# Performance work log

Measured on AMD Instinct MI355X. Metric: run time of the kernel, lower is better.

## Reference

```python
"""One inference step of a hybrid diffusion / flow-matching backbone (context-as-prefix, adaLN).

Each of the DEPTH layers runs three token mixers in parallel on the same RMS-normalised,
adaLN-modulated input, all fed by ONE combined input projection:
  A) 2-D neighbourhood attention over the latent grid (8 heads x 64) with a learned per-head
     relative-position bias; latent queries additionally attend to ALL context keys in the same softmax.
  B) multi-scale pooling mixer (4 channel groups, centred mean windows 2/4/8/16, minus token).
  C) Conformer convolution module (GLU -> depthwise conv width 31 -> LayerNorm -> swish).
Each branch is projected to D_MODEL, merged with per-channel sigmoid gates (from the input), then one
output projection; gated residual; then a SwiGLU FFN sub-layer; one final RMSNorm.
Context tokens use c_ctx for modulation and only see context tokens; latent tokens use c.

Inputs:
  x_prompt (BATCH, SEQ, D_MODEL)        context tokens of new requests (group i)
  x_sample (DEC_BATCH, DEC_SEQ, D_MODEL) noisy latent tokens (group ii), grid width GRID_W
  cache_k, cache_v (DEC_BATCH, DEPTH, PAST_LEN, NA_HEADS, NA_HEAD_DIM) cached context keys / values
  c (DEC_BATCH, D_MODEL) conditioning vectors; c_ctx (D_MODEL,) learned context conditioning
  followed by the per-layer weights (stacked over DEPTH) and final_g.
Output tuple:
  (y_prompt (BATCH, SEQ, D_MODEL),
   y_sample (DEC_BATCH, DEC_SEQ, D_MODEL),
   new_k (BATCH, DEPTH, SEQ, NA_HEADS, NA_HEAD_DIM),
   new_v (BATCH, DEPTH, SEQ, NA_HEADS, NA_HEAD_DIM))
"""
import jax, jax.numpy as jnp
from jax import lax
import numpy as np

D_MODEL = 1024
BATCH = 16
SEQ = 256
DEPTH = 4
DEC_BATCH = 2
DEC_SEQ = 1024
PAST_LEN = 256

GRID_W = 64
NA_HEADS = 8
NA_HEAD_DIM = D_MODEL // 16
NA_WIDTH = NA_HEADS * NA_HEAD_DIM
NA_KH = 8
NA_KW = 16
POOL_WINDOWS = (2, 4, 8, 16)
POOL_GROUPS = 4
POOL_WIDTH = D_MODEL // 4
POOL_GROUP_DIM = POOL_WIDTH // POOL_GROUPS
CONV_WIDTH = D_MODEL // 4
CONV_K = 31
N_BRANCH = 3
N_IN = 3 * NA_WIDTH + POOL_WIDTH + 2 * CONV_WIDTH + N_BRANCH * D_MODEL
FFN_HIDDEN = ((8 * D_MODEL + 3 * 256 - 1) // (3 * 256)) * 256
N_MOD = 6
EPS = 1e-6
NEG_INF = -1e30


def _rmsnorm(x, g):
    xf = x.astype(jnp.float32)
    y = xf * lax.rsqrt(jnp.mean(xf * xf, axis=-1, keepdims=True) + EPS)
    return (y * g.astype(jnp.float32)).astype(x.dtype)


def _layernorm(x, g, b):
    xf = x.astype(jnp.float32)
    mu = jnp.mean(xf, axis=-1, keepdims=True)
    xc = xf - mu
    y = xc * lax.rsqrt(jnp.mean(xc * xc, axis=-1, keepdims=True) + EPS)
    return (y * g.astype(jnp.float32) + b.astype(jnp.float32)).astype(x.dtype)


def _modulation(cond, w_mod, b_mod):
    m = jax.nn.silu(cond) @ w_mod + b_mod
    return jnp.split(m[:, None, :], N_MOD, axis=-1)


def _split_in(u):
    B, L, _ = u.shape
    bounds = np.cumsum([NA_WIDTH, NA_WIDTH, NA_WIDTH, POOL_WIDTH, 2 * CONV_WIDTH]).tolist()
    q, k, v, p_in, c_in, g_in = jnp.split(u, bounds, axis=-1)
    shp = (B, L, NA_HEADS, NA_HEAD_DIM)
    return q.reshape(shp), k.reshape(shp), v.reshape(shp), p_in, c_in, g_in


def _context_attention(q, k, v):
    B, L, H, dh = q.shape
    s = jnp.einsum('bqhd,bkhd->bhqk', q, k).astype(jnp.float32) * (dh ** -0.5)
    p = jax.nn.softmax(s, axis=-1).astype(v.dtype)
    return jnp.einsum('bhqk,bkhd->bqhd', p, v).reshape(B, L, H * dh)


def _neighbourhood_attention(q, k, v, k_ctx, v_ctx, rpb):
    B, L, H, dh = q.shape
    rows = L // GRID_W
    kh = min(NA_KH, rows)
    r = jnp.arange(rows)
    row_start = jnp.clip(r - kh // 2, 0, rows - kh)
    row_idx = row_start[:, None] + jnp.arange(kh)[None, :]
    c = jnp.arange(GRID_W)
    col_start = jnp.clip(c - NA_KW // 2, 0, GRID_W - NA_KW)
    col_in = (c[None, :] >= col_start[:, None]) & (c[None, :] < col_start[:, None] + NA_KW)
    qg = q.reshape(B, rows, GRID_W, H, dh)
    kg = k.reshape(B, rows, GRID_W, H, dh)[:, row_idx]
    vg = v.reshape(B, rows, GRID_W, H, dh)[:, row_idx]
    scale = dh ** -0.5
    s_loc = jnp.einsum('brqhd,brjkhd->bhrqjk', qg, kg).astype(jnp.float32) * scale
    ri = (row_idx - r[:, None]) + NA_KH - 1
    ci = jnp.clip(c[None, :] - c[:, None], -(NA_KW - 1), NA_KW - 1) + NA_KW - 1
    bias = rpb[:, ri[:, None, :, None], ci[None, :, None, :]]
    s_loc = jnp.where(col_in[None, None, None, :, None, :],
                      s_loc + bias[None].astype(jnp.float32), NEG_INF)
    s_ctx = jnp.einsum('brqhd,bchd->bhrqc', qg, k_ctx).astype(jnp.float32) * scale
    n_loc = kh * GRID_W
    s = jnp.concatenate([s_loc.reshape(B, H, rows, GRID_W, n_loc), s_ctx], axis=-1)
    p = jax.nn.softmax(s, axis=-1)
    p_loc = p[..., :n_loc].reshape(B, H, rows, GRID_W, kh, GRID_W).astype(v.dtype)
    p_ctx = p[..., n_loc:].astype(v.dtype)
    o = (jnp.einsum('bhrqjk,brjkhd->brqhd', p_loc, vg)
         + jnp.einsum('bhrqc,bchd->brqhd', p_ctx, v_ctx))
    return o.reshape(B, L, H * dh)


def _pool_mixer(p_in, w_pool, pool_scale):
    B, L, C = p_in.shape
    pf = p_in.astype(jnp.float32)
    cs = jnp.concatenate([jnp.zeros((B, 1, C), jnp.float32), lax.cumsum(pf, axis=1)], axis=1)
    t = jnp.arange(L)
    outs = []
    for g, w in enumerate(POOL_WINDOWS):
        lo = jnp.clip(t - w // 2, 0, L)
        hi = jnp.clip(t - w // 2 + w, 0, L)
        seg = cs[:, :, g * POOL_GROUP_DIM:(g + 1) * POOL_GROUP_DIM]
        cnt = (hi - lo).astype(jnp.float32)[None, :, None]
        outs.append((seg[:, hi] - seg[:, lo]) / cnt)
    pooled = (jnp.concatenate(outs, axis=-1) - pf).astype(p_in.dtype)
    y = jnp.einsum('blgc,gcd->blgd', pooled.reshape(B, L, POOL_GROUPS, POOL_GROUP_DIM), w_pool)
    return y.reshape(B, L, POOL_WIDTH) * pool_scale


def _conv_mixer(c_in, w_dw, b_dw, conv_norm_g, conv_norm_b):
    a, g = jnp.split(c_in, 2, axis=-1)
    h = a * jax.nn.sigmoid(g)
    h = lax.conv_general_dilated(h, w_dw[:, None, :], window_strides=(1,),
                                 padding=[(CONV_K // 2, CONV_K // 2)],
                                 dimension_numbers=('NWC', 'WIO', 'NWC'),
                                 feature_group_count=CONV_WIDTH) + b_dw
    h = _layernorm(h, conv_norm_g, conv_norm_b)
    return jax.nn.silu(h)


def _layer(x, mod, k_ctx, v_ctx, norm1_g, norm2_g, w_in, b_gate, rpb, w_oa, w_pool, pool_scale,
           w_ob, w_dw, b_dw, conv_norm_g, conv_norm_b, w_oc, w_out, w_gu, w_down):
    shift1, scale1, gate1, shift2, scale2, gate2 = mod
    B, L, D = x.shape
    h = _rmsnorm(x, norm1_g) * (1 + scale1) + shift1
    u = h @ w_in
    q, k, v, p_in, c_in, g_in = _split_in(u)
    if k_ctx is None:
        y_a = _context_attention(q, k, v)
        kv_out = (k, v)
    else:
        y_a = _neighbourhood_attention(q, k, v, k_ctx, v_ctx, rpb)
        kv_out = None
    y_a = y_a @ w_oa
    y_b = _pool_mixer(p_in, w_pool, pool_scale) @ w_ob
    y_c = _conv_mixer(c_in, w_dw, b_dw, conv_norm_g, conv_norm_b) @ w_oc
    gates = jax.nn.sigmoid(g_in + b_gate).reshape(B, L, N_BRANCH, D)
    merged = gates[:, :, 0] * y_a + gates[:, :, 1] * y_b + gates[:, :, 2] * y_c
    x = x + gate1 * (merged @ w_out)
    h2 = _rmsnorm(x, norm2_g) * (1 + scale2) + shift2
    a, b = jnp.split(h2 @ w_gu, 2, axis=-1)
    x = x + gate2 * ((jax.nn.silu(a) * b) @ w_down)
    return x, kv_out


def setup_inputs(seed: int = 0) -> dict:
    key = jax.random.key(seed)
    ks = jax.random.split(key, 32)

    def nrm(k, shape, scale):
        return scale * jax.random.normal(k, shape, jnp.float32)

    D = D_MODEL
    kv_shape = (DEC_BATCH, DEPTH, PAST_LEN, NA_HEADS, NA_HEAD_DIM)
    return {
        "x_prompt": nrm(ks[0], (BATCH, SEQ, D), 1.0),
        "x_sample": nrm(ks[1], (DEC_BATCH, DEC_SEQ, D), 1.0),
        "cache_k": nrm(ks[2], kv_shape, 1.0),
        "cache_v": nrm(ks[3], kv_shape, 1.0),
        "c": nrm(ks[4], (DEC_BATCH, D), 1.0),
        "c_ctx": nrm(ks[5], (D,), 1.0),
        "w_mod": nrm(ks[6], (DEPTH, D, N_MOD * D), 0.5 * D ** -0.5),
        "b_mod": nrm(ks[7], (DEPTH, N_MOD * D), 0.02),
        "norm1_g": 1.0 + nrm(ks[8], (DEPTH, D), 0.05),
        "norm2_g": 1.0 + nrm(ks[9], (DEPTH, D), 0.05),
        "w_in": nrm(ks[10], (DEPTH, D, N_IN), D ** -0.5),
        "b_gate": nrm(ks[11], (DEPTH, N_BRANCH * D), 0.02),
        "rpb": nrm(ks[12], (DEPTH, NA_HEADS, 2 * NA_KH - 1, 2 * NA_KW - 1), 0.1),
        "w_oa": nrm(ks[13], (DEPTH, NA_WIDTH, D), NA_WIDTH ** -0.5),
        "w_pool": nrm(ks[14], (DEPTH, POOL_GROUPS, POOL_GROUP_DIM, POOL_GROUP_DIM), POOL_GROUP_DIM ** -0.5),
        "pool_scale": 1.0 + nrm(ks[15], (DEPTH, POOL_WIDTH), 0.05),
        "w_ob": nrm(ks[16], (DEPTH, POOL_WIDTH, D), POOL_WIDTH ** -0.5),
        "w_dw": nrm(ks[17], (DEPTH, CONV_K, CONV_WIDTH), CONV_K ** -0.5),
        "b_dw": nrm(ks[18], (DEPTH, CONV_WIDTH), 0.02),
        "conv_norm_g": 1.0 + nrm(ks[19], (DEPTH, CONV_WIDTH), 0.05),
        "conv_norm_b": nrm(ks[20], (DEPTH, CONV_WIDTH), 0.02),
        "w_oc": nrm(ks[21], (DEPTH, CONV_WIDTH, D), CONV_WIDTH ** -0.5),
        "w_out": nrm(ks[22], (DEPTH, D, D), D ** -0.5),
        "w_gu": nrm(ks[23], (DEPTH, D, 2 * FFN_HIDDEN), D ** -0.5),
        "w_down": nrm(ks[24], (DEPTH, FFN_HIDDEN, D), FFN_HIDDEN ** -0.5),
        "final_g": 1.0 + nrm(ks[25], (D,), 0.05),
    }


def reference(x_prompt, x_sample, cache_k, cache_v, c, c_ctx, w_mod, b_mod, norm1_g, norm2_g,
              w_in, b_gate, rpb, w_oa, w_pool, pool_scale, w_ob, w_dw, b_dw, conv_norm_g,
              conv_norm_b, w_oc, w_out, w_gu, w_down, final_g):
    xp = x_prompt
    xs = x_sample
    ks_out, vs_out = [], []
    for l in range(DEPTH):
        prm = dict(norm1_g=norm1_g[l], norm2_g=norm2_g[l], w_in=w_in[l], b_gate=b_gate[l],
                   rpb=rpb[l], w_oa=w_oa[l], w_pool=w_pool[l], pool_scale=pool_scale[l],
                   w_ob=w_ob[l], w_dw=w_dw[l], b_dw=b_dw[l], conv_norm_g=conv_norm_g[l],
                   conv_norm_b=conv_norm_b[l], w_oc=w_oc[l], w_out=w_out[l], w_gu=w_gu[l],
                   w_down=w_down[l])
        mod_ctx = _modulation(c_ctx[None, :], w_mod[l], b_mod[l])
        mod_lat = _modulation(c, w_mod[l], b_mod[l])
        xp, kv = _layer(xp, mod_ctx, None, None, **prm)
        xs, _ = _layer(xs, mod_lat, cache_k[:, l], cache_v[:, l], **prm)
        ks_out.append(kv[0])
        vs_out.append(kv[1])
    y_prompt = _rmsnorm(xp, final_g)
    y_sample = _rmsnorm(xs, final_g)
    new_k = jnp.stack(ks_out, axis=1)
    new_v = jnp.stack(vs_out, axis=1)
    return (y_prompt, y_sample, new_k, new_v)
```

## Files before the change

kernel.hip:

```cpp
#include <hip/hip_runtime.h>
#include <cstdio>
#include <cstdint>

#ifndef MK_PER_PHASE
#define MK_PER_PHASE 0
#endif

#ifndef MK_REPEAT
#define MK_REPEAT 0
#endif
#define MK_REPS(bit) ((MK_REPEAT >> (bit)) & 1 ? 2 : 1)
#ifndef MK_VAR
#define MK_VAR 0
#endif

constexpr int D = 1024, MP = 4096, MS = 2048, M = MP + MS, DEPTH = 4;
constexpr int NIN = 5376, FFN = 2816, NGU = 2 * FFN, NMOD = 6 * D;
constexpr int NAW = 512, PW = 256, CW = 256, CONVK = 31;
constexpr float EPS = 1e-6f;
constexpr float LOG2E = 1.4426950408889634f;
constexpr float QSCALE = 0.125f * LOG2E;

constexpr size_t MiB = 1u << 20;
constexpr size_t WS_CTL = 0, CTL_ZERO_BYTES = 5 * MiB / 4;
constexpr int CW_BAR = 4096;
constexpr int CF_MODRAW = 16384;
constexpr int CF_C1 = CF_MODRAW + DEPTH * 3 * NMOD;
constexpr int CF_C2 = CF_C1 + DEPTH * 3 * NIN;
constexpr int CF_RSS = CF_C2 + DEPTH * 3 * NGU;
constexpr int CF_END = CF_RSS + 9 * M;
static_assert((size_t)CF_END * 4 <= CTL_ZERO_BYTES, "control region");
constexpr size_t WS_MODT = 2 * MiB;
constexpr size_t WS_WIN = 4 * MiB;
constexpr size_t WS_WGU = 46 * MiB;
constexpr size_t WS_WDN = 90 * MiB;
constexpr size_t WS_WBR = 112 * MiB;
constexpr size_t WS_WOUT = 120 * MiB;
constexpr size_t WS_X = 128 * MiB;
constexpr size_t WS_XG = 152 * MiB;
constexpr size_t WS_Q = 164 * MiB, WS_K = 170 * MiB;
constexpr size_t WS_VT = 176 * MiB;
constexpr size_t WS_KC = 182 * MiB;
constexpr size_t WS_VTC = 184 * MiB;
constexpr size_t WS_PIN = 186 * MiB;
constexpr size_t WS_CIN = 189 * MiB;
constexpr size_t WS_G = 195 * MiB;
constexpr size_t WS_ABR = 231 * MiB;
constexpr size_t WS_MF = 243 * MiB;
constexpr size_t WS_MB = 267 * MiB;
constexpr size_t WS_ACT = 279 * MiB;
constexpr size_t WS_END = 312 * MiB;
constexpr size_t VT_SAMPLE_OFF = (size_t)16 * 8 * 64 * 256;

constexpr size_t OUT_Y = 0, OUT_K = (size_t)M * D, OUT_V = OUT_K + (size_t)16 * DEPTH * 256 * 512;

#define GAS __attribute__((address_space(1)))
#define LAS __attribute__((address_space(3)))
typedef unsigned short bf16_t;
typedef short bf16x8 __attribute__((ext_vector_type(8)));
typedef float f32x4 __attribute__((ext_vector_type(4)));
typedef float f32x2 __attribute__((ext_vector_type(2)));
typedef float f32x16 __attribute__((ext_vector_type(16)));
typedef unsigned u32x4 __attribute__((ext_vector_type(4)));
typedef unsigned u32x2 __attribute__((ext_vector_type(2)));
typedef __bf16 bf16x2_t __attribute__((ext_vector_type(2)));
#define LDS_WAIT() asm volatile("s_waitcnt lgkmcnt(0)" ::: "memory")

__device__ __forceinline__ unsigned pk2(float lo, float hi) { f32x2 v = {lo, hi}; bf16x2_t b = __builtin_convertvector(v, bf16x2_t); return __builtin_bit_cast(unsigned, b); }
__device__ __forceinline__ u32x4 pk8(f32x4 a, f32x4 b) { u32x4 w; w.x = pk2(a[0], a[1]); w.y = pk2(a[2], a[3]); w.z = pk2(b[0], b[1]); w.w = pk2(b[2], b[3]); return w; }
__device__ __forceinline__ float bf_lo(unsigned w) { return __uint_as_float(w << 16); }
__device__ __forceinline__ float bf_hi(unsigned w) { return __uint_as_float(w & 0xffff0000u); }
__device__ __forceinline__ float sigmoidf_(float x) { return __builtin_amdgcn_rcpf(1.0f + __builtin_amdgcn_exp2f(-LOG2E * x)); }
__device__ __forceinline__ float wave_sum(float v) {
#pragma unroll
    for (int o = 1; o < 64; o <<= 1) v += __shfl_xor(v, o);
    return v;
}
__device__ __forceinline__ int pos_of_key(int t) { return (t & ~12) | ((t & 4) << 1) | ((t & 8) >> 1); }
__device__ __forceinline__ int mod_row_of_pm(int pm) { return pm < 16 ? 0 : 1 + ((pm - 16) >> 2); }

namespace pg8 {
constexpr int BM = 256, BK = 64, HALF = 128, HTB = HALF * BK * 2  , STAGE_BYTES = 8 * HTB, NXCD = 8, WGM = 4;
__host__ __device__ __forceinline__ int lds_byte(int r, int c) { return r * 128 + ((((c >> 3) ^ (r >> 1)) & 7) << 4) + (c & 7) * 2; }
__host__ __device__ __forceinline__ void stage_rc(int b, int& R, int& C) { R = b >> 7; C = (((b >> 4) ^ (R >> 1)) & 7) * 8; }
__host__ __device__ __forceinline__ int perm32(int rho) { const int n = rho >> 4, i = rho & 15; return 8 * (i >> 2) + 4 * n + (i & 3); }

struct Unit { int pm, pn, k0, nt, kind, half; };
struct Gemm { const bf16_t* A; const bf16_t* Bt; int lda, ldb; };

struct TileOrder {
    int nM, nN, nwg, G, c, nt;
    __device__ void init(int M_, int N_, int K_, int G_, int c_) { nM = M_ / BM; nN = N_ / BM; nwg = nM * nN; G = G_; c = c_; nt = K_ / BK; }
    __device__ bool next(int i, Unit& u) const {
        const long L = (long)i * G + c; if (L >= nwg) return false;
        int wgid = (int)L; { const int q = nwg / NXCD, r = nwg % NXCD, xcd = wgid % NXCD, off = wgid / NXCD; wgid = (xcd < r ? xcd * (q + 1) : r * (q + 1) + (xcd - r) * q) + off; }
        const int nig = WGM * nN, gid = wgid / nig, fm = gid * WGM, gsz = (nM - fm) < WGM ? (nM - fm) : WGM;
        u.pm = fm + ((wgid % nig) % gsz); u.pn = (wgid % nig) / gsz; u.k0 = 0; u.nt = nt; u.kind = 0; u.half = 0; return true;
    }
};
struct TileOrderGU {
    TileOrder base;
    __device__ void init(int M_, int N_, int K_, int G_, int c_) { base.init(M_, N_, K_, G_, c_); }
    __device__ bool next(int i, Unit& u) const {
        if (i < 2) return base.next(i, u);
        if (i > 2 || base.c >= 32 || base.G != 256) { if (base.G == 256) return false; return base.next(i, u); }
        const int c = base.c, xcd = c & 7, off = 64 + ((c >> 3) & 1);
        const int wgid = xcd * 66 + off;
        const int nig = WGM * base.nN, gid = wgid / nig, fm = gid * WGM, gsz = (base.nM - fm) < WGM ? (base.nM - fm) : WGM;
        u.pm = fm + ((wgid % nig) % gsz); u.pn = (wgid % nig) / gsz; u.k0 = 0; u.nt = base.nt; u.kind = 0; u.half = 1 + (c >> 4); return true;
    }
};
struct PanelOrder {
    int c, nseg, ka, na, kb, nb, kc, nc;
    __device__ bool next(int i, Unit& u) const {
        if (c >= 96 || i >= nseg) return false;
        const int T = (c & 7) * 12 + (c >> 3);
        u.pm = T >> 2; u.pn = T & 3; u.k0 = i == 0 ? ka : (i == 1 ? kb : kc); u.nt = i == 0 ? na : (i == 1 ? nb : nc); u.kind = i; u.half = 0; return true;
    }
};

template <class Epi, class Sched>
__device__ __forceinline__ void gemm_phase(LAS unsigned char* lds, const Gemm g, const Sched& S, const Epi& E) {
    int tid = threadIdx.x; asm volatile("" : "+v"(tid));
    const int wid = __builtin_amdgcn_readfirstlane(tid >> 6), lane = tid & 63, wr = wid >> 2, wc = wid & 3, fr = lane & 15, fq = lane >> 4;
    unsigned voffA[2], voffB[2];
#pragma unroll
    for (int i = 0; i < 2; ++i) { int R, C; stage_rc(tid * 16 + i * 8192, R, C); const int Rb = (R & ~31) + perm32(R & 31);
        voffA[i] = (unsigned)(R * g.lda + C) * 2u; voffB[i] = (unsigned)(Rb * g.ldb + C) * 2u; }
    const size_t kstep = (size_t)(BK * 2);
    const size_t hstepA = (size_t)HALF * g.lda * 2, hstepB = (size_t)HALF * g.ldb * 2;
    const size_t tstepA = 2 * hstepA, tstepB = 2 * hstepB;
    const unsigned ldsw = (unsigned)wid * 1024u;
    const int aoffk[2] = {lds_byte(wr * 64 + fr, fq * 8), lds_byte(wr * 64 + fr, fq * 8 + 32)}, boffk[2] = {lds_byte(wc * 32 + fr, fq * 8), lds_byte(wc * 32 + fr, fq * 8 + 32)};
#define PG8_SA(b, h) (((b) * 2 + (h)) * HTB)
#define PG8_SB(b, h) ((4 + (b) * 2 + (h)) * HTB)
#define PG8_STAGE(bufoff, gbase, voff) do { _Pragma("unroll") for (int _i = 0; _i < 2; ++_i) \
        __builtin_amdgcn_global_load_lds((const unsigned*)((const char*)(gbase) + (voff)[_i]), (LAS unsigned*)(lds + (bufoff) + ldsw + _i * 8192), 16, 0, 0); } while (0)
#define PG8_LDA(dst, b, h) do { _Pragma("unroll") for (int m = 0; m < 4; ++m) _Pragma("unroll") for (int k = 0; k < 2; ++k) dst[m][k] = *(const LAS bf16x8*)(lds + PG8_SA(b, h) + aoffk[k] + m * 2048); } while (0)
#define PG8_LDB(dst, b, h) do { _Pragma("unroll") for (int n = 0; n < 2; ++n) _Pragma("unroll") for (int k = 0; k < 2; ++k) dst[n][k] = *(const LAS bf16x8*)(lds + PG8_SB(b, h) + boffk[k] + n * 2048); } while (0)
#define PG8_MMA(ai, bj, At, Bt) do { __builtin_amdgcn_s_setprio(1); _Pragma("unroll") for (int m = 0; m < 4; ++m) _Pragma("unroll") for (int n = 0; n < 2; ++n) _Pragma("unroll") for (int k = 0; k < 2; ++k) \
        acc[ai][bj][m][n] = __builtin_amdgcn_mfma_f32_16x16x32_bf16(Bt[n][k], At[m][k], acc[ai][bj][m][n], 0, 0, 0); __builtin_amdgcn_s_setprio(0); } while (0)
#define PG8_WAIT_V(n) asm volatile("s_waitcnt vmcnt(" #n ")" ::: "memory")
#define PG8_WAIT_L(n) asm volatile("s_waitcnt lgkmcnt(" #n ")" ::: "memory")
#define PG8_BAR __builtin_amdgcn_s_barrier()
#define PG8_SCHED __builtin_amdgcn_sched_barrier(0)
    Unit cur, nxt; int ui = 0;
    if (!S.next(0, cur)) return;
    f32x4 acc[2][2][4][2];
#pragma unroll
    for (int a = 0; a < 2; ++a)
#pragma unroll
        for (int b = 0; b < 2; ++b)
#pragma unroll
            for (int m = 0; m < 4; ++m)
#pragma unroll
                for (int n = 0; n < 2; ++n) acc[a][b][m][n] = (f32x4){0.f, 0.f, 0.f, 0.f};
    bf16x8 At[4][2], B0[2][2], B1[2][2];
    const char* cA = (const char*)g.A + (size_t)cur.pm * tstepA + (size_t)cur.k0 * 2; const char* cB = (const char*)g.Bt + (size_t)cur.pn * tstepB + (size_t)cur.k0 * 2;
    PG8_STAGE(PG8_SB(0, 0), cB, voffB); PG8_STAGE(PG8_SB(0, 1), cB + hstepB, voffB); PG8_STAGE(PG8_SA(0, 0), cA, voffA); PG8_STAGE(PG8_SA(0, 1), cA + hstepA, voffA);
    if (wr == 1) PG8_BAR;
    PG8_WAIT_V(2); PG8_BAR;
    PG8_STAGE(PG8_SB(1, 0), cB + kstep, voffB); PG8_STAGE(PG8_SA(1, 0), cA + kstep, voffA); PG8_STAGE(PG8_SB(1, 1), cB + hstepB + kstep, voffB);
    PG8_WAIT_V(6); PG8_BAR;
    for (;;) {
        const bool has_next = S.next(ui + 1, nxt);
        const char* nA = has_next ? (const char*)g.A + (size_t)nxt.pm * tstepA + (size_t)nxt.k0 * 2 : cA; const char* nB = has_next ? (const char*)g.Bt + (size_t)nxt.pn * tstepB + (size_t)nxt.k0 * 2 : cB;
        const int nt = cur.nt;
        const bool do0 = cur.half != 2, do1 = cur.half != 1;
        for (int t = 0; t < nt; t += 2) {
            const bool last = (t == nt - 2);
            const char* a1 = cA + (size_t)(t + 1) * kstep;
            const char* a2 = last ? nA : cA + (size_t)(t + 2) * kstep; const char* b2 = last ? nB : cB + (size_t)(t + 2) * kstep;
            const char* a3 = a2 + kstep; const char* b3 = b2 + kstep;
            PG8_LDB(B0, 0, 0); PG8_LDB(B1, 0, 1); PG8_SCHED; PG8_LDA(At, 0, 0); PG8_STAGE(PG8_SA(1, 1), a1 + hstepA, voffA);
            PG8_WAIT_V(8); PG8_WAIT_L(0); PG8_BAR; if (do0) { PG8_MMA(0, 0, At, B0); PG8_MMA(0, 1, At, B1); } PG8_BAR; PG8_SCHED;
            PG8_LDA(At, 0, 1); PG8_STAGE(PG8_SB(0, 0), b2, voffB); PG8_STAGE(PG8_SB(0, 1), b2 + hstepB, voffB); PG8_STAGE(PG8_SA(0, 0), a2, voffA);
            PG8_WAIT_V(8); PG8_WAIT_L(0); PG8_BAR; if (do1) { PG8_MMA(1, 0, At, B0); PG8_MMA(1, 1, At, B1); } PG8_BAR; PG8_SCHED;
            PG8_LDB(B0, 1, 0); PG8_LDB(B1, 1, 1); PG8_SCHED; PG8_LDA(At, 1, 0); PG8_STAGE(PG8_SA(0, 1), a2 + hstepA, voffA);
            PG8_WAIT_V(8); PG8_WAIT_L(0); PG8_BAR; if (do0) { PG8_MMA(0, 0, At, B0); PG8_MMA(0, 1, At, B1); } PG8_BAR; PG8_SCHED;
            PG8_LDA(At, 1, 1); PG8_STAGE(PG8_SB(1, 0), b3, voffB); PG8_STAGE(PG8_SB(1, 1), b3 + hstepB, voffB); PG8_STAGE(PG8_SA(1, 0), a3, voffA);
            PG8_WAIT_V(8); PG8_WAIT_L(0); PG8_BAR; if (do1) { PG8_MMA(1, 0, At, B0); PG8_MMA(1, 1, At, B1); } PG8_BAR; PG8_SCHED;
        }
        if (wr == 0) PG8_BAR;
        E(acc, cur, wr, wc, fr, fq);
        if (!has_next) break;
#pragma unroll
        for (int a = 0; a < 2; ++a)
#pragma unroll
            for (int b = 0; b < 2; ++b)
#pragma unroll
                for (int m = 0; m < 4; ++m)
#pragma unroll
                    for (int n = 0; n < 2; ++n) acc[a][b][m][n] = (f32x4){0.f, 0.f, 0.f, 0.f};
        cur = nxt; cA = nA; cB = nB; ++ui;
// ... 573 lines not shown
    nloc = mine > 0u ? mine : 1u; nx = cnt > 0u ? cnt : 1u;
}
__device__ __forceinline__ void xcd_barrier(XcdBarrier& b) {
    asm volatile("s_waitcnt vmcnt(0)" ::: "memory");
    __syncthreads();
    if (threadIdx.x == 0) {
        unsigned* bar = b.bar;
        __builtin_amdgcn_s_waitcnt(0);
        unsigned nloc = b.nloc, nx = b.nx;
        if (nloc == 0u) { xcd_barrier_complete(bar, b.x, nloc, nx); b.nloc = nloc; b.nx = nx; }
        const unsigned old = xb_add(&bar[XB_XSUB(b.x)], 1u);
        const unsigned gen = old / nloc;
        if (old + 1u == (gen + 1u) * nloc) {
            __builtin_amdgcn_fence(__ATOMIC_RELEASE, "agent");
            asm volatile("s_waitcnt vmcnt(0)" ::: "memory");
            const unsigned og = xb_add(&bar[XB_TOP], 1u);
            const unsigned tg = og / nx;
            if (og + 1u == (tg + 1u) * nx) xb_add(&bar[XB_TOPGEN], 1u);
            else XB_SPIN(xb_ld(&bar[XB_TOPGEN]) == tg, bar);
            __builtin_amdgcn_fence(__ATOMIC_ACQUIRE, "agent");
            xb_add(&bar[XB_XGEN(b.x)], 1u);
            asm volatile("s_waitcnt vmcnt(0)" ::: "memory");
        } else {
            XB_SPIN(xb_ld(&bar[XB_XGEN(b.x)]) == gen, bar);
            __builtin_amdgcn_fence(__ATOMIC_ACQUIRE, "agent");
            asm volatile("s_waitcnt vmcnt(0)" ::: "memory");
        }
    }
    __syncthreads();
}

constexpr int TP_PITCH = 65, TP_BYTES = 64 * TP_PITCH * 4;
template <bool WITH_C, bool GU_PERM>
__device__ __forceinline__ void transpose_item(const float* W, int N, bf16_t* WT, int ldt, int kcol0, LAS float* scr, int item, int lane,
                                               const float* shraw  , const float* shb  , float* csum  ) {
    const int nblk = N / 64, kb = item / nblk, nb = item % nblk, k0 = 64 * kb, n0 = 64 * nb;
    {
        const int r4 = lane >> 4, c4 = lane & 15;
        f32x4 v[16];
#pragma unroll
        for (int i = 0; i < 16; ++i) v[i] = __builtin_nontemporal_load((const f32x4*)(W + (size_t)(k0 + 4 * i + r4) * N + n0 + 4 * c4));
#pragma unroll
        for (int i = 0; i < 16; ++i) { LAS float* p = scr + (4 * i + r4) * TP_PITCH + 4 * c4; p[0] = v[i][0]; p[1] = v[i][1]; p[2] = v[i][2]; p[3] = v[i][3]; }
    }
    const int c = lane & 7, nn = lane >> 3;
    f32x4 sh[3][2];
    if (WITH_C) {
#pragma unroll
        for (int r = 0; r < 3; ++r)
#pragma unroll
            for (int h = 0; h < 2; ++h) sh[r][h] = *(const f32x4*)(shraw + (size_t)r * NMOD + k0 + 8 * c + 4 * h) + *(const f32x4*)(shb + k0 + 8 * c + 4 * h);
    }
    LDS_WAIT(); asm volatile("" ::: "memory");
#pragma unroll
    for (int j = 0; j < 8; ++j) {
        const int n = 8 * j + nn; const LAS float* s = scr + (8 * c) * TP_PITCH + n;
        float w[8];
#pragma unroll
        for (int q = 0; q < 8; ++q) w[q] = s[q * TP_PITCH];
        u32x4 o; o.x = pk2(w[0], w[1]); o.y = pk2(w[2], w[3]); o.z = pk2(w[4], w[5]); o.w = pk2(w[6], w[7]);
        int nrow = n0 + n;
        if (GU_PERM) nrow = nrow < FFN ? ((nrow >> 7) * 256 + (nrow & 127)) : (((nrow - FFN) >> 7) * 256 + 128 + ((nrow - FFN) & 127));
        *(u32x4*)(WT + (size_t)nrow * ldt + kcol0 + k0 + 8 * c) = o;
        if (WITH_C) {
            float d0 = 0.f, d1 = 0.f, d2 = 0.f;
#pragma unroll
            for (int q = 0; q < 8; ++q) { d0 += sh[0][q >> 2][q & 3] * w[q]; d1 += sh[1][q >> 2][q & 3] * w[q]; d2 += sh[2][q >> 2][q & 3] * w[q]; }
#pragma unroll
            for (int x = 1; x < 8; x <<= 1) { d0 += __shfl_xor(d0, x); d1 += __shfl_xor(d1, x); d2 += __shfl_xor(d2, x); }
            if (c == 0) { atomicAdd(csum + n0 + n, d0); atomicAdd(csum + N + n0 + n, d1); atomicAdd(csum + 2 * N + n0 + n, d2); }
        }
    }
    LDS_WAIT(); asm volatile("" ::: "memory");
}

constexpr int NWAVES = 8;
constexpr int I_IN = 16 * (NIN / 64), I_GU = 16 * (NGU / 64), I_DN = (FFN / 64) * 16, I_OUT = 16 * 16, I_OA = 8 * 16, I_OC = 4 * 16;
constexpr int I_LAYER = I_IN + I_GU + I_DN + I_OUT + I_OA + I_OC;
#ifndef MK_TAIL
#define MK_TAIL I_LAYER
#endif
constexpr int I_TAIL = MK_TAIL, I_HEAD = I_LAYER - I_TAIL;
constexpr int I_MIX = (I_TAIL >= 512) ? 512 : 0;
#define TRANSPOSE_LAYER_ITEM(l_, r0_, scr_, lane_) do { const int tl_ = (l_); int tr_ = (r0_); \
        const float* shraw1_ = MODRAW + (size_t)(tl_ * 3) * NMOD; const float* shraw2_ = MODRAW + (size_t)(tl_ * 3) * NMOD + 3 * D; \
        if (tr_ < I_IN) { transpose_item<true, false>(w_in + (size_t)tl_ * D * NIN, NIN, WIN + (size_t)tl_ * NIN * D, D, 0, scr_, tr_, lane_, shraw1_, b_mod + (size_t)tl_ * NMOD, C1 + (size_t)(tl_ * 3) * NIN); break; } tr_ -= I_IN; \
        if (tr_ < I_GU) { transpose_item<true, true>(w_gu + (size_t)tl_ * D * NGU, NGU, WGU + (size_t)tl_ * NGU * D, D, 0, scr_, tr_, lane_, shraw2_, b_mod + (size_t)tl_ * NMOD + 3 * D, C2 + (size_t)(tl_ * 3) * NGU); break; } tr_ -= I_GU; \
        if (tr_ < I_DN) { transpose_item<false, false>(w_down + (size_t)tl_ * FFN * D, D, WDN + (size_t)tl_ * D * FFN, FFN, 0, scr_, tr_, lane_, nullptr, nullptr, nullptr); break; } tr_ -= I_DN; \
        if (tr_ < I_OUT) { transpose_item<false, false>(w_out + (size_t)tl_ * D * D, D, WOUT + (size_t)tl_ * D * D, D, 0, scr_, tr_, lane_, nullptr, nullptr, nullptr); break; } tr_ -= I_OUT; \
        if (tr_ < I_OA) { transpose_item<false, false>(w_oa + (size_t)tl_ * NAW * D, D, WBR + (size_t)tl_ * D * D, D, 0, scr_, tr_, lane_, nullptr, nullptr, nullptr); break; } tr_ -= I_OA; \
        transpose_item<false, false>(w_oc + (size_t)tl_ * CW * D, D, WBR + (size_t)tl_ * D * D, D, 768, scr_, tr_, lane_, nullptr, nullptr, nullptr); } while (0)
constexpr int LDS_BYTES = 163840;
static_assert(8 * TP_BYTES <= LDS_BYTES, "LDS map");
constexpr int NPHASE = 2 + 6 * DEPTH + 1;

struct Args {
    const float* in[26]; float* out; unsigned char* ws; int ph_lo, ph_hi;
};

__global__ void __launch_bounds__(NWAVES * 64, 2) fwd_kernel(Args args) {
    extern __shared__ __attribute__((aligned(16))) unsigned char lds_raw[];
    LAS unsigned char* lds = (LAS unsigned char*)lds_raw;
    const int tid = threadIdx.x, lane = tid & 63, wave = __builtin_amdgcn_readfirstlane(tid >> 6);
    const int G = gridDim.x, bx = blockIdx.x;
    const int vcu = (G % 8 == 0) ? (bx % 8) * (G / 8) + bx / 8 : bx;
    const int gw = vcu * NWAVES + wave, NGW = G * NWAVES;
    unsigned char* ws = args.ws;
    float* ctlf = (float*)(ws + WS_CTL);
    const float* x_prompt = args.in[0]; const float* x_sample = args.in[1]; const float* cache_k = args.in[2]; const float* cache_v = args.in[3];
    const float* cvec = args.in[4]; const float* c_ctx = args.in[5]; const float* w_mod = args.in[6]; const float* b_mod = args.in[7];
    const float* norm1_g = args.in[8]; const float* norm2_g = args.in[9]; const float* w_in = args.in[10]; const float* b_gate = args.in[11];
    const float* rpb = args.in[12]; const float* w_oa = args.in[13]; const float* w_pool = args.in[14]; const float* pool_scale = args.in[15];
    const float* w_ob = args.in[16]; const float* w_dw = args.in[17]; const float* b_dw = args.in[18]; const float* conv_norm_g = args.in[19];
    const float* conv_norm_b = args.in[20]; const float* w_oc = args.in[21]; const float* w_out = args.in[22]; const float* w_gu = args.in[23];
    const float* w_down = args.in[24]; const float* final_g = args.in[25];
    float* MODRAW = ctlf + CF_MODRAW; float* C1 = ctlf + CF_C1; float* C2 = ctlf + CF_C2; float* RSS = ctlf + CF_RSS;
    float* MODT = (float*)(ws + WS_MODT);
    bf16_t* WIN = (bf16_t*)(ws + WS_WIN); bf16_t* WGU = (bf16_t*)(ws + WS_WGU); bf16_t* WDN = (bf16_t*)(ws + WS_WDN); bf16_t* WBR = (bf16_t*)(ws + WS_WBR); bf16_t* WOUT = (bf16_t*)(ws + WS_WOUT);
    float* X = (float*)(ws + WS_X); bf16_t* XG = (bf16_t*)(ws + WS_XG);
    bf16_t* Qb = (bf16_t*)(ws + WS_Q); bf16_t* Kb = (bf16_t*)(ws + WS_K); bf16_t* VT = (bf16_t*)(ws + WS_VT); bf16_t* KC = (bf16_t*)(ws + WS_KC); bf16_t* VTC = (bf16_t*)(ws + WS_VTC);
    bf16_t* PIN = (bf16_t*)(ws + WS_PIN); bf16_t* CIN = (bf16_t*)(ws + WS_CIN); bf16_t* GT = (bf16_t*)(ws + WS_G); bf16_t* ABR = (bf16_t*)(ws + WS_ABR);
    float* MF = (float*)(ws + WS_MF); bf16_t* MB = (bf16_t*)(ws + WS_MB); bf16_t* ACT = (bf16_t*)(ws + WS_ACT);

#if !MK_PER_PHASE
    XcdBarrier bar = xcd_barrier_post((unsigned*)(ws + WS_CTL) + CW_BAR);
#define GRID_BAR() xcd_barrier(bar)
#else
#define GRID_BAR() do {} while (0)
#endif
    const int lo = args.ph_lo, hi = args.ph_hi;
#define IN(k) (lo <= (k) && (k) < hi)
#define SEAM(k) do { if (IN(k) && IN((k) + 1)) GRID_BAR(); } while (0)

    for (int rep_ = 0; rep_ < MK_REPS(4); ++rep_) { if (rep_) GRID_BAR();
    float* MODRAW_W = rep_ ? MF : MODRAW; float* C1_W = rep_ ? MF + DEPTH * 3 * NMOD : C1; float* C2_W = rep_ ? MF + DEPTH * 3 * (NMOD + NIN) : C2;
    if (IN(0)) {
        LAS float* sil = (LAS float*)lds; LAS float* red = (LAS float*)(lds + 16384);
        for (int i = tid; i < 3 * D; i += NWAVES * 64) { const float s = i < D ? c_ctx[i] : cvec[i - D]; sil[i] = s * sigmoidf_(s); }
        __syncthreads();
        for (int it = vcu; it < DEPTH * 24 * 8; it += G) {
            const int l = it / 192, rem = it % 192, nc = rem >> 3, kq = rem & 7, k0 = kq * 128 + wave * 16, n0 = nc * 256 + 4 * lane;
            const float* wp = w_mod + ((size_t)l * D + k0) * NMOD + n0;
            f32x4 w[16];
#pragma unroll
            for (int kk = 0; kk < 16; ++kk) w[kk] = __builtin_nontemporal_load((const f32x4*)(wp + (size_t)kk * NMOD));
            f32x4 a0 = {0.f, 0.f, 0.f, 0.f}, a1 = a0, a2 = a0;
#pragma unroll
            for (int kk = 0; kk < 16; ++kk) { a0 += sil[k0 + kk] * w[kk]; a1 += sil[D + k0 + kk] * w[kk]; a2 += sil[2 * D + k0 + kk] * w[kk]; }
#pragma unroll
            for (int e = 0; e < 4; ++e) { red[(wave * 12 + e) * 64 + lane] = a0[e]; red[(wave * 12 + 4 + e) * 64 + lane] = a1[e]; red[(wave * 12 + 8 + e) * 64 + lane] = a2[e]; }
            __syncthreads();
            for (int o = tid; o < 12 * 64; o += NWAVES * 64) {
                float s = 0.f;
#pragma unroll
                for (int ww = 0; ww < 8; ++ww) s += red[ww * 768 + o];
                const int q = o >> 6, ln = o & 63, r = q >> 2, e = q & 3;
                atomicAdd(MODRAW_W + (size_t)(l * 3 + r) * NMOD + nc * 256 + 4 * ln + e, s);
            }
            __syncthreads();
        }
    }
    SEAM(0);

    if (IN(1)) {
        LAS float* scr = (LAS float*)(lds + wave * TP_BYTES);
        constexpr int I_T = I_LAYER + (DEPTH - 1) * I_HEAD;
// ... 74 lines not shown
                const int q = it & 3, which = (it >> 2) % 6, lr = it / 24, l = lr / 3, col = q * 256 + 4 * lane;
                const float* mraw = MODRAW + (size_t)lr * NMOD; const float* bm = b_mod + (size_t)l * NMOD;
                f32x4 v;
                if (which == 0) v = *(const f32x4*)(norm1_g + (size_t)l * D + col) * (*(const f32x4*)(mraw + D + col) + *(const f32x4*)(bm + D + col) + 1.0f);
                else if (which == 1) v = *(const f32x4*)(mraw + col) + *(const f32x4*)(bm + col);
                else if (which == 2) v = *(const f32x4*)(mraw + 2 * D + col) + *(const f32x4*)(bm + 2 * D + col);
                else if (which == 3) v = *(const f32x4*)(norm2_g + (size_t)l * D + col) * (*(const f32x4*)(mraw + 4 * D + col) + *(const f32x4*)(bm + 4 * D + col) + 1.0f);
                else if (which == 4) v = *(const f32x4*)(mraw + 3 * D + col) + *(const f32x4*)(bm + 3 * D + col);
                else v = *(const f32x4*)(mraw + 5 * D + col) + *(const f32x4*)(bm + 5 * D + col);
                *(f32x4*)(MODT + ((size_t)lr * 6 + which) * D + col) = v;
            }
        }
        LDS_WAIT(); __syncthreads();
    }
    }
    SEAM(1);

    for (int l = 0; l < DEPTH; ++l) {
        const int p0 = 2 + 6 * l;
        const float* modt_l = MODT + (size_t)l * 3 * 6 * D;
        for (int rep_ = 0; rep_ < MK_REPS(0); ++rep_) { if (rep_) GRID_BAR();
        if (IN(p0)) {
            pg8::Gemm g{XG, WIN + (size_t)l * NIN * D, D, D};
            pg8::TileOrder S; S.init(M, NIN, D, G, bx);
            EpiIn E{RSS + (size_t)(2 * l) * M, C1 + (size_t)(l * 3) * NIN, b_gate + (size_t)l * 3072, Qb, Kb, VT, PIN, CIN, GT,
                    args.out + OUT_K + (size_t)l * 256 * 512, args.out + OUT_V + (size_t)l * 256 * 512};
            pg8::gemm_phase<EpiIn, pg8::TileOrder>(lds, g, S, E);
        }
        }
        SEAM(p0);
        for (int rep_ = 0; rep_ < MK_REPS(1); ++rep_) { if (rep_) GRID_BAR();
        if (IN(p0 + 1)) {
            AttnPtrs AP{Qb, Kb, VT, KC + (size_t)l * 2 * 256 * 512, VTC + (size_t)l * 2 * 8 * 64 * 256, ABR};
            PcPtrs PP{PIN, CIN, w_dw + (size_t)l * CONVK * CW, b_dw + (size_t)l * CW, conv_norm_g + (size_t)l * CW, conv_norm_b + (size_t)l * CW, ABR};
            int lane_p = lane; asm volatile("" : "+v"(lane_p));
            if (vcu < 128) {
                LAS float* rpl = (LAS float*)(lds + 1024); LAS float* parts = (LAS float*)(lds + 16384);
                LAS unsigned char* kl = lds + 53248; LAS unsigned char* vl = kl + PA_K_BYTES;
                const float* rpb_l = rpb + (size_t)l * 8 * 15 * 31;
                for (int i = wave * 64 + lane_p; i < 8 * 15 * 31; i += NWAVES * 64) rpl[i] = rpb_l[i] * LOG2E;
                if (!(rep_ && MK_VAR == 1)) attn_sample_block(AP, kl, vl, rpl, parts, vcu, wave, lane_p);
                { const int pu = vcu * NWAVES + wave; if (pu < 768 && !(rep_ && (MK_VAR == 4 || MK_VAR == 5))) pool_unit(PP, pu, lane_p); }
            } else {
                LAS float* wl = (LAS float*)lds; LAS unsigned char* kl = lds + 49152; LAS unsigned char* vl = kl + PA_K_BYTES;
                const int bh = vcu - 128;
                for (int i = wave * 64 + lane_p; i < 47 * CW / 4; i += NWAVES * 64) { const int j = i / (CW / 4) - 7;
                    *(LAS f32x4*)(wl + 4 * i) = (j >= 0 && j < CONVK) ? *(const f32x4*)(PP.wdw + 4 * (i - 7 * (CW / 4))) : (f32x4){0.f, 0.f, 0.f, 0.f}; }
                { StageRegs R; attn_stage_load(R, AP.K + (size_t)((bh >> 3) * 256) * NAW + (bh & 7) * 64, AP.Vt + (size_t)(bh * 64) * 256, 256, 256, wave * 64 + lane_p); attn_stage_store(R, 256, kl, vl, wave * 64 + lane_p); }
                LDS_WAIT(); __syncthreads();
                if (!(rep_ && (MK_VAR == 2 || MK_VAR == 5))) attn_prompt_lds(AP, kl, vl, bh, wave, lane_p);
                { const int it = bh * NWAVES + wave;
                    if (it < 768) { if (!(rep_ && (MK_VAR == 3 || MK_VAR == 5))) conv_unit(PP, wl, it, lane_p); } }
                if (I_MIX > 0 && bh >= 96 && l + 1 < DEPTH && !rep_) {
                    __syncthreads();
                    LAS float* scr = (LAS float*)(lds + wave * TP_BYTES);
#pragma unroll 1
                    for (int r = I_LAYER - I_MIX + (bh - 96) * NWAVES + wave; r < I_LAYER; r += 32 * NWAVES) TRANSPOSE_LAYER_ITEM(l + 1, r, scr, lane_p);
                    LDS_WAIT();
                }
            }
            __syncthreads();
        }
        }
        SEAM(p0 + 1);
        const int t192 = (bx & 7) * 32 + (bx >> 3), pm192 = t192 >> 3, pn192 = t192 & 7;
        const bool has192 = (G == 256);
        for (int rep_ = 0; rep_ < MK_REPS(2); ++rep_) { if (rep_) GRID_BAR();
        if (IN(p0 + 2)) {
            EpiBranch192 E{GT, MB};
            if (has192) g192::gemm<EpiBranch192>(lds, ABR, D, WBR + (size_t)l * D * D, D, pm192, pn192, 16, E);
        }
        }
        SEAM(p0 + 2);
        for (int rep_ = 0; rep_ < MK_REPS(5); ++rep_) { if (rep_) GRID_BAR();
        if (IN(p0 + 3)) {
            EpiRes192 E{rep_ ? MF : X, rep_ ? ACT : XG, modt_l + 2 * D, modt_l + 3 * D, rep_ ? (float*)ABR : RSS + (size_t)(2 * l + 1) * M};
            if (has192) g192::gemm<EpiRes192>(lds, MB, D, WOUT + (size_t)l * D * D, D, pm192, pn192, 16, E);
        }
        }
        SEAM(p0 + 3);
        for (int rep_ = 0; rep_ < MK_REPS(3); ++rep_) { if (rep_) GRID_BAR();
        if (IN(p0 + 4)) {
            pg8::Gemm g{XG, WGU + (size_t)l * NGU * D, D, D};
            pg8::TileOrderGU S; S.init(M, NGU, D, G, bx);
            EpiGU E{RSS + (size_t)(2 * l + 1) * M, C2 + (size_t)(l * 3) * NGU, ACT};
            pg8::gemm_phase<EpiGU, pg8::TileOrderGU>(lds, g, S, E);
            if (I_TAIL > 0 && l + 1 < DEPTH && G == 256 && bx >= 32) {
                int lane_b = lane; asm volatile("" : "+v"(lane_b));
                LAS float* scr = (LAS float*)(lds + wave * TP_BYTES);
#pragma unroll 1
                for (int r = I_HEAD + (bx - 32) * NWAVES + wave; r < I_LAYER - I_MIX; r += 224 * NWAVES) TRANSPOSE_LAYER_ITEM(l + 1, r, scr, lane_b);
                LDS_WAIT(); __syncthreads();
            }
        }
        }
        SEAM(p0 + 4);
        for (int rep_ = 0; rep_ < MK_REPS(6); ++rep_) { if (rep_) GRID_BAR();
        if (IN(p0 + 5)) {
            EpiRes192 E{rep_ ? MF : X, rep_ ? MB : XG, modt_l + 5 * D, MODT + (size_t)((l + 1) % DEPTH) * 3 * 6 * D, rep_ ? (float*)ABR : RSS + (size_t)(2 * l + 2) * M};
            if (has192) g192::gemm<EpiRes192>(lds, ACT, FFN, WDN + (size_t)l * D * FFN, FFN, pm192, pn192, FFN / 64, E);
        }
        }
        SEAM(p0 + 5);
    }
    if (IN(NPHASE - 1)) {
        for (int row = gw; row < M; row += NGW) {
            const float rinv = 1.0f / sqrtf(RSS[(size_t)8 * M + row] * (1.0f / D) + EPS);
#pragma unroll
            for (int j = 0; j < 4; ++j) {
                const int col = 256 * j + 4 * lane;
                const f32x4 v = *(const f32x4*)(X + (size_t)row * D + col) * rinv * *(const f32x4*)(final_g + col);
                __builtin_nontemporal_store(v, (f32x4*)(args.out + OUT_Y + (size_t)row * D + col));
            }
        }
    }
#undef IN
#undef SEAM
}

extern "C" void kernel_launch(void* const* d_in, const int* in_sizes, int n_in, void* d_out, int out_size, void* d_ws, size_t ws_size, hipStream_t stream) {
    static int grid = 0;
    if (grid == 0) {
        if (n_in != 26 || ws_size < WS_END) { fprintf(stderr, "kernel_launch: expected 26 inputs and >= %zu bytes of workspace; got %d, %zu\n", (size_t)WS_END, n_in, ws_size); grid = -1; return; }
        int dev = 0, cus = 0;
        if (hipGetDevice(&dev) != hipSuccess || hipDeviceGetAttribute(&cus, hipDeviceAttributeMultiprocessorCount, dev) != hipSuccess) { grid = -1; return; }
        if (hipFuncSetAttribute((const void*)fwd_kernel, hipFuncAttributeMaxDynamicSharedMemorySize, LDS_BYTES) != hipSuccess) { fprintf(stderr, "kernel_launch: hipFuncSetAttribute failed\n"); grid = -1; return; }
        (void)hipGetLastError();
        grid = cus;
    }
    if (grid < 0) return;
    (void)hipMemsetAsync((char*)d_ws + WS_CTL, 0, CTL_ZERO_BYTES, stream);
    Args a{};
    for (int i = 0; i < 26; ++i) a.in[i] = (const float*)d_in[i];
    a.out = (float*)d_out; a.ws = (unsigned char*)d_ws;
#if MK_PER_PHASE
    for (int p = 0; p < NPHASE; ++p) { a.ph_lo = p; a.ph_hi = p + 1; hipLaunchKernelGGL(fwd_kernel, dim3(grid), dim3(NWAVES * 64), LDS_BYTES, stream, a); }
#else
    a.ph_lo = 0; a.ph_hi = NPHASE;
    hipLaunchKernelGGL(fwd_kernel, dim3(grid), dim3(NWAVES * 64), LDS_BYTES, stream, a);
#endif
}
```

Measured before the change: 1.318 ms.

## Rebalance GU GEMM tiles and background weight transposes across workgroups

The gate-up GEMM phase now runs on 232 of the 256 workgroups when background work is active. The remaining 24 workgroups do only next-layer weight transposes, covering the first I_BG1 items. Workgroups 128-231 pick up the rest of the transposes after their GEMM tiles. The tile scheduler is rewritten to spread the leftover half-tiles over the GEMM workers by XCD. This aims to balance GEMM tail imbalance against transpose work, at the cost of fewer GEMM workers and a more intricate split.

```diff
diff --git a/kernel.hip b/kernel.hip
--- a/kernel.hip
+++ b/kernel.hip
@@ -99,17 +99,23 @@
     }
 };
 struct TileOrderGU {
-    TileOrder base;
-    __device__ void init(int M_, int N_, int K_, int G_, int c_) { base.init(M_, N_, K_, G_, c_); }
+    int nM, nN, nwg, nw, c, nt;
+    __device__ void init(int M_, int N_, int K_, int nw_, int c_) { nM = M_ / BM; nN = N_ / BM; nwg = nM * nN; nw = nw_; c = c_; nt = K_ / BK; }
+    __device__ __forceinline__ void done(const Unit&, int) const {}
+    __device__ void tile_of(int L, Unit& u) const {
+        const int wgid = (L % NXCD) * (nwg / NXCD) + L / NXCD;
+        const int nig = WGM * nN, gid = wgid / nig, fm = gid * WGM, gsz = (nM - fm) < WGM ? (nM - fm) : WGM;
+        u.pm = fm + ((wgid % nig) % gsz); u.pn = (wgid % nig) / gsz; u.k0 = 0; u.nt = nt; u.kind = 0;
+    }
     __device__ bool next(int i, Unit& u) const {
-        if (i < 2) return base.next(i, u);
-        if (i > 2 || base.c >= 32 || base.G != 256) { if (base.G == 256) return false; return base.next(i, u); }
-        const int c = base.c, xcd = c & 7, off = 64 + ((c >> 3) & 1);
-        const int wgid = xcd * 66 + off;
-        const int nig = WGM * base.nN, gid = wgid / nig, fm = gid * WGM, gsz = (base.nM - fm) < WGM ? (base.nM - fm) : WGM;
-        u.pm = fm + ((wgid % nig) % gsz); u.pn = (wgid % nig) / gsz; u.k0 = 0; u.nt = base.nt; u.kind = 0; u.half = 1 + (c >> 4); return true;
+        if (c >= nw || i > 2) return false;
+        if (i < 2) { tile_of(i * nw + c, u); u.half = 0; return true; }
+        const int j = c >> 3, per = (nwg - 2 * nw) / NXCD;
+        if (j >= 2 * per) return false;
+        tile_of(2 * nw + (j >> 1) * NXCD + (c & 7), u); u.half = 1 + (j & 1); return true;
     }
 };
+
 struct PanelOrder {
     int c, nseg, ka, na, kb, nb, kc, nc;
     __device__ bool next(int i, Unit& u) const {
@@ -849,6 +855,11 @@
 #endif
 constexpr int I_TAIL = MK_TAIL, I_HEAD = I_LAYER - I_TAIL;
 constexpr int I_MIX = (I_TAIL >= 512) ? 512 : 0;
+#ifndef MK_BG1
+#define MK_BG1 1536
+#endif
+constexpr int I_BG1 = MK_BG1;
+static_assert(I_HEAD + I_BG1 <= I_LAYER - I_MIX, "background split");
 #define TRANSPOSE_LAYER_ITEM(l_, r0_, scr_, lane_) do { const int tl_ = (l_); int tr_ = (r0_); \
         const float* shraw1_ = MODRAW + (size_t)(tl_ * 3) * NMOD; const float* shraw2_ = MODRAW + (size_t)(tl_ * 3) * NMOD + 3 * D; \
         if (tr_ < I_IN) { transpose_item<true, false>(w_in + (size_t)tl_ * D * NIN, NIN, WIN + (size_t)tl_ * NIN * D, D, 0, scr_, tr_, lane_, shraw1_, b_mod + (size_t)tl_ * NMOD, C1 + (size_t)(tl_ * 3) * NIN); break; } tr_ -= I_IN; \
@@ -1089,14 +1100,19 @@
         for (int rep_ = 0; rep_ < MK_REPS(3); ++rep_) { if (rep_) GRID_BAR();
         if (IN(p0 + 4)) {
             pg8::Gemm g{XG, WGU + (size_t)l * NGU * D, D, D};
-            pg8::TileOrderGU S; S.init(M, NGU, D, G, bx);
+            const bool bg = (I_TAIL > 0 && l + 1 < DEPTH && G == 256);
+            const int nw = bg ? 232 : 256;
+            pg8::TileOrderGU S; S.init(M, NGU, D, nw, bx);
             EpiGU E{RSS + (size_t)(2 * l + 1) * M, C2 + (size_t)(l * 3) * NGU, ACT};
             pg8::gemm_phase<EpiGU, pg8::TileOrderGU>(lds, g, S, E);
-            if (I_TAIL > 0 && l + 1 < DEPTH && G == 256 && bx >= 32) {
+            if (bg && bx >= 128) {
                 int lane_b = lane; asm volatile("" : "+v"(lane_b));
                 LAS float* scr = (LAS float*)(lds + wave * TP_BYTES);
+                const bool conv_only = bx >= nw;
+                const int r0 = conv_only ? I_HEAD + (bx - 232) * NWAVES + wave : I_HEAD + I_BG1 + (bx - 128) * NWAVES + wave;
+                const int r1 = conv_only ? I_HEAD + I_BG1 : I_LAYER - I_MIX, rs = conv_only ? 24 * NWAVES : 104 * NWAVES;
 #pragma unroll 1
-                for (int r = I_HEAD + (bx - 32) * NWAVES + wave; r < I_LAYER - I_MIX; r += 224 * NWAVES) TRANSPOSE_LAYER_ITEM(l + 1, r, scr, lane_b);
+                for (int r = r0; r < r1; r += rs) TRANSPOSE_LAYER_ITEM(l + 1, r, scr, lane_b);
                 LDS_WAIT(); __syncthreads();
             }
         }
```

Result: no change. 1.310 ms (-0.5%).
